# Kernel tuning notes

Measured on AMD Instinct MI355X. Metric: run time of the kernel, lower is better.

The kernel has to match this reference:

```python
"""Hybrid bidirectional encoder block (Hymba-style parallel head groups).

Each layer: sandwich RMSNorm around (a) a token-mixing sub-layer whose single combined
input projection is partitioned into a Hyena order-2 group (bidirectional implicit long
convolution via FFT between short-conv gates) and a differential-attention group (rotary
q/k, two softmax maps per head, learned lambda), concatenated into one output projection;
and (b) a dense squared-ReLU MLP.

Inputs: x (BATCH, SEQ, D_MODEL) float32 plus per-layer parameters stacked on a leading DEPTH axis.
Output: (BATCH, SEQ, D_MODEL).
"""
import math
import jax
import jax.numpy as jnp
from jax import lax

D_MODEL = 1024
BATCH = 8
SEQ = 4096
DEPTH = 1

HYENA_WIDTH = D_MODEL // 2
ATTN_WIDTH = D_MODEL - HYENA_WIDTH
ATTN_HEAD_DIM = 64
ATTN_HEADS = ATTN_WIDTH // (2 * ATTN_HEAD_DIM)
IN_WIDTH = 3 * HYENA_WIDTH + 3 * ATTN_WIDTH
FILTER_EMB_DIM = 33
FILTER_ORDER = 64
FILTER_TARGET = 1e-2
FILTER_FAST_DECAY_PCT = 0.3
FILTER_SLOW_DECAY_PCT = 1.5
D_FF = 4 * D_MODEL
ROPE_THETA = 10000.0
Q_BLOCK = 128
NORM_EPS = 1e-6
SUBLN_EPS = 1e-5


F32 = jnp.float32


def rms_norm(x, gain, eps=NORM_EPS):
    xf = x.astype(F32)
    y = xf * lax.rsqrt(jnp.mean(xf * xf, axis=-1, keepdims=True) + eps)
    return (y * gain.astype(F32)).astype(x.dtype)


def short_conv_centred(u, w, b):
    L = u.shape[1]
    up = jnp.pad(u, ((0, 0), (1, 1), (0, 0)))
    return up[:, 0:L] * w[0] + up[:, 1:L + 1] * w[1] + up[:, 2:L + 2] * w[2] + b


def hyena_positional_features(L):
    bands = (FILTER_EMB_DIM - 1) // 2
    t = jnp.linspace(0.0, 1.0, L, dtype=F32)[:, None]
    w = (2.0 * math.pi / L) * jnp.arange(L, dtype=F32)[:, None]
    f = jnp.linspace(1e-4, bands - 1, bands, dtype=F32)[None, :]
    fw = f * w
    return jnp.concatenate([t, jnp.cos(fw), -jnp.sin(fw)], axis=-1)


def hyena_decay_window(L):
    t = jnp.linspace(0.0, 1.0, L, dtype=F32)[:, None]
    max_decay = math.log(FILTER_TARGET) / FILTER_FAST_DECAY_PCT
    min_decay = math.log(FILTER_TARGET) / FILTER_SLOW_DECAY_PCT
    deltas = jnp.linspace(min_decay, max_decay, HYENA_WIDTH, dtype=F32)[None, :]
    return jnp.exp(-t * jnp.abs(deltas))


def implicit_filters(z, decay, w1, b1, w2, b2, w3, b3, w4, freq):
    freq = freq.astype(F32)
    h = jnp.sin(freq * (z @ w1.astype(F32) + b1.astype(F32)))
    h = jnp.sin(freq * (h @ w2.astype(F32) + b2.astype(F32)))
    h = jnp.sin(freq * (h @ w3.astype(F32) + b3.astype(F32)))
    h = (h @ w4.astype(F32)).reshape(z.shape[0], 2, HYENA_WIDTH)
    h = h * decay[:, None, :]
    return h[:, 0], h[:, 1]


def fft_conv(u, h):
    L = u.shape[1]
    n = 2 * L
    uf = jnp.fft.rfft(u, n=n, axis=1)
    hf = jnp.fft.rfft(h, n=n, axis=0)
    return jnp.fft.irfft(uf * hf[None], n=n, axis=1)[:, :L]


def bidirectional_long_conv(u, h_fwd, h_bwd, bias):
    u32 = u.astype(F32)
    y_fwd = fft_conv(u32, h_fwd)
    y_bwd = jnp.flip(fft_conv(jnp.flip(u32, axis=1), h_bwd), axis=1)
    return y_fwd + y_bwd + u32 * bias.astype(F32)


def hyena_mixer(u, conv_w, conv_b, h_fwd, h_bwd, filt_bias):
    u = short_conv_centred(u, conv_w, conv_b)
    x0, x1, v = jnp.split(u, 3, axis=-1)
    y = bidirectional_long_conv(v * x1, h_fwd, h_bwd, filt_bias)
    return (y * x0.astype(F32)).astype(u.dtype)


def rope_tables(L):
    inv = ROPE_THETA ** (-jnp.arange(0, ATTN_HEAD_DIM, 2, dtype=F32) / ATTN_HEAD_DIM)
    ang = jnp.arange(L, dtype=F32)[:, None] * inv[None, :]
    ang = jnp.concatenate([ang, ang], axis=-1)
    return jnp.cos(ang), jnp.sin(ang)


def apply_rope(x, cos, sin):
    x = x.astype(F32)
    x1, x2 = jnp.split(x, 2, axis=-1)
    rot = jnp.concatenate([-x2, x1], axis=-1)
    return x * cos[None, :, None, None, :] + rot * sin[None, :, None, None, :]


def differential_attention(q, k, v, lam):
    B, S = q.shape[0], q.shape[1]
    nb = S // Q_BLOCK
    qb = q.reshape(B, nb, Q_BLOCK, ATTN_HEADS, 2, ATTN_HEAD_DIM).transpose(1, 0, 3, 4, 2, 5)
    kt = k.transpose(0, 2, 3, 1, 4)
    vt = v.astype(F32).transpose(0, 2, 1, 3)

    def block(q_blk):
        s = jnp.einsum('bhcqd,bhcsd->bhcqs', q_blk, kt)
        p = jax.nn.softmax(s, axis=-1)
        w = p[:, :, 0] - lam * p[:, :, 1]
        return jnp.einsum('bhqs,bhse->bhqe', w, vt)

    o = lax.map(block, qb)
    return o.transpose(1, 0, 3, 2, 4).reshape(B, S, ATTN_HEADS, 2 * ATTN_HEAD_DIM)


def setup_inputs(seed: int = 0) -> dict:
    key = jax.random.key(seed)
    ks = jax.random.split(key, 32)

    def nrm(k, shape, std):
        return std * jax.random.normal(k, shape, F32)

    def gain(k, n):
        return 1.0 + nrm(k, (DEPTH, n), 0.01)

    return {
        'x': jax.random.normal(ks[0], (BATCH, SEQ, D_MODEL), F32),
        'attn_pre_gain': gain(ks[1], D_MODEL),
        'attn_post_gain': gain(ks[2], D_MODEL),
        'w_in': nrm(ks[3], (DEPTH, D_MODEL, IN_WIDTH), D_MODEL ** -0.5),
        'conv_w': nrm(ks[4], (DEPTH, 3, 3 * HYENA_WIDTH), 3 ** -0.5),
        'conv_b': nrm(ks[5], (DEPTH, 3 * HYENA_WIDTH), 0.02),
        'filt_w1': nrm(ks[6], (DEPTH, FILTER_EMB_DIM, FILTER_ORDER), FILTER_EMB_DIM ** -0.5),
        'filt_b1': nrm(ks[7], (DEPTH, FILTER_ORDER), 0.1),
        'filt_w2': nrm(ks[8], (DEPTH, FILTER_ORDER, FILTER_ORDER), FILTER_ORDER ** -0.5),
        'filt_b2': nrm(ks[9], (DEPTH, FILTER_ORDER), 0.1),
        'filt_w3': nrm(ks[10], (DEPTH, FILTER_ORDER, FILTER_ORDER), FILTER_ORDER ** -0.5),
        'filt_b3': nrm(ks[11], (DEPTH, FILTER_ORDER), 0.1),
        'filt_w4': nrm(ks[12], (DEPTH, FILTER_ORDER, 2 * HYENA_WIDTH), 0.02),
        'filt_freq': 1.0 + nrm(ks[13], (DEPTH, FILTER_ORDER), 0.01),
        'filt_bias': nrm(ks[14], (DEPTH, HYENA_WIDTH), 1.0),
        'lam_q1': nrm(ks[15], (DEPTH, ATTN_HEAD_DIM), 0.1),
        'lam_k1': nrm(ks[16], (DEPTH, ATTN_HEAD_DIM), 0.1),
        'lam_q2': nrm(ks[17], (DEPTH, ATTN_HEAD_DIM), 0.1),
        'lam_k2': nrm(ks[18], (DEPTH, ATTN_HEAD_DIM), 0.1),
        'subln_gain': gain(ks[19], 2 * ATTN_HEAD_DIM),
        'w_out': nrm(ks[20], (DEPTH, HYENA_WIDTH + ATTN_WIDTH, D_MODEL), (HYENA_WIDTH + ATTN_WIDTH) ** -0.5),
        'mlp_pre_gain': gain(ks[21], D_MODEL),
        'mlp_post_gain': gain(ks[22], D_MODEL),
        'w_up': nrm(ks[23], (DEPTH, D_MODEL, D_FF), D_MODEL ** -0.5),
        'w_down': nrm(ks[24], (DEPTH, D_FF, D_MODEL), D_FF ** -0.5),
    }


def reference(x, attn_pre_gain, attn_post_gain, w_in, conv_w, conv_b, filt_w1, filt_b1, filt_w2, filt_b2,
              filt_w3, filt_b3, filt_w4, filt_freq, filt_bias, lam_q1, lam_k1, lam_q2, lam_k2, subln_gain,
              w_out, mlp_pre_gain, mlp_post_gain, w_up, w_down):
    B, S, _ = x.shape
    z = hyena_positional_features(S)
    decay = hyena_decay_window(S)
    cos, sin = rope_tables(S)
    scale = ATTN_HEAD_DIM ** -0.5
    for l in range(DEPTH):
        h = rms_norm(x, attn_pre_gain[l])
        proj = h @ w_in[l]
        u_hy = proj[..., :3 * HYENA_WIDTH]
        q, k, v = jnp.split(proj[..., 3 * HYENA_WIDTH:], 3, axis=-1)

        h_fwd, h_bwd = implicit_filters(z, decay, filt_w1[l], filt_b1[l], filt_w2[l], filt_b2[l],
                                        filt_w3[l], filt_b3[l], filt_w4[l], filt_freq[l])
        y_hy = hyena_mixer(u_hy, conv_w[l], conv_b[l], h_fwd, h_bwd, filt_bias[l])

        q = apply_rope(q.reshape(B, S, ATTN_HEADS, 2, ATTN_HEAD_DIM), cos, sin) * scale
        k = apply_rope(k.reshape(B, S, ATTN_HEADS, 2, ATTN_HEAD_DIM), cos, sin)
        v = v.reshape(B, S, ATTN_HEADS, 2 * ATTN_HEAD_DIM)
        lam_init = 0.8 - 0.6 * math.exp(-0.3 * l)
        lam = (jnp.exp(jnp.sum(lam_q1[l].astype(F32) * lam_k1[l].astype(F32)))
               - jnp.exp(jnp.sum(lam_q2[l].astype(F32) * lam_k2[l].astype(F32))) + lam_init)
        o = differential_attention(q, k, v, lam)
        o = rms_norm(o, subln_gain[l], SUBLN_EPS) * (1.0 - lam_init)
        y_attn = o.reshape(B, S, ATTN_WIDTH).astype(x.dtype)

        mix = jnp.concatenate([y_hy, y_attn], axis=-1) @ w_out[l]
        x = x + rms_norm(mix, attn_post_gain[l])

        h = rms_norm(x, mlp_pre_gain[l])
        y = jnp.square(jax.nn.relu(h @ w_up[l])) @ w_down[l]
        x = x + rms_norm(y, mlp_post_gain[l])
    return x
```

## Files before the change

### kernel.hip

```cpp
#include <hip/hip_runtime.h>
#include <hip/hip_cooperative_groups.h>
#include <cstdio>
#include <cstdint>
#include <cmath>
namespace cg = cooperative_groups;
#ifndef MK_COOP
#define MK_COOP 1
#endif
namespace pg8 {
#define PG8_LAS __attribute__((address_space(3)))
typedef unsigned short bf16_t;
typedef short bf16x8 __attribute__((ext_vector_type(8)));
typedef float f32x4 __attribute__((ext_vector_type(4)));
typedef unsigned u32x4 __attribute__((ext_vector_type(4)));
constexpr int BM = 256, BK = 64, HALF = 128, HTB = HALF * BK * 2  , STAGE_BYTES = 8 * HTB, NXCD = 8, WGM = 8;

__host__ __device__ __forceinline__ int lds_byte(int r, int c) { const int st = (r >> 4) * 2 + (c >> 5), rr = r & 15, cc = c & 31, ob = rr * 64 + cc * 2; return st * 1024 + (ob ^ (((ob >> 9) & 1) << 5)); }
__host__ __device__ __forceinline__ void stage_rc(int b, int& R, int& C) { const int st = b / 1024, sb = b % 1024, swz = sb ^ (((sb >> 9) & 1) << 5); R = (st >> 1) * 16 + swz / 64; C = (st & 1) * 32 + (swz % 64) / 2; }
__host__ __device__ __forceinline__ int perm32(int rho) { const int n = rho >> 4, i = rho & 15; return 8 * (i >> 2) + 4 * n + (i & 3); }

struct Unit { int pm, pn; };
struct Gemm { const bf16_t* A; const bf16_t* Bt; int M, N, K; };

struct StaticOrder {
    int nM, nN, nwg, G, c;
    __host__ __device__ void init(int M, int N, int G_, int c_) { nM = M / BM; nN = N / BM; nwg = nM * nN; G = G_; c = c_; }
    __host__ __device__ bool next(int i, Unit& u) const {
        const long L = (long)i * G + c; if (L >= nwg) return false;
        int wgid = (int)L; { const int q = nwg / NXCD, r = nwg % NXCD, xcd = wgid % NXCD, off = wgid / NXCD; wgid = (xcd < r ? xcd * (q + 1) : r * (q + 1) + (xcd - r) * q) + off; }
        const int nig = WGM * nN, gid = wgid / nig, fm = gid * WGM, gsz = (nM - fm) < WGM ? (nM - fm) : WGM;
        u.pm = fm + ((wgid % nig) % gsz); u.pn = (wgid % nig) / gsz; return true;
    }
    __device__ __forceinline__ void a_ready(const Unit&) const {}
    __device__ __forceinline__ void done(const Unit&) const {}
};

__device__ __forceinline__ unsigned cvt_pk_bf16(float lo, float hi) { unsigned r; asm volatile("v_cvt_pk_bf16_f32 %0, %1, %2" : "=v"(r) : "v"(lo), "v"(hi)); return r; }
typedef float f32x2 __attribute__((ext_vector_type(2)));
typedef float f32x2 __attribute__((ext_vector_type(2)));
template <int ACT> struct EpiBf16 {
    static constexpr bool PERM = true, AFTER_DRAIN = false;
    bf16_t* O; int ldc;
    __device__ __forceinline__ void operator()(const f32x4 (&acc)[2][2][4][2], const Unit& u, int wr, int wc, int fr, int fq) const {
        const int row0 = u.pm * BM + wr * 64 + fr; const int col0 = u.pn * BM + wc * 32 + 8 * fq;
#pragma unroll
        for (int ai = 0; ai < 2; ++ai)
#pragma unroll
            for (int m = 0; m < 4; ++m) { bf16_t* rowp = O + (size_t)(row0 + ai * HALF + m * 16) * ldc + col0;
#pragma unroll
                for (int bj = 0; bj < 2; ++bj) { f32x4 v0 = acc[ai][bj][m][0], v1 = acc[ai][bj][m][1];
                    if (ACT == 1) {
#pragma unroll
                        for (int j = 0; j < 4; ++j) { float a = v0[j] > 0.f ? v0[j] : 0.f; v0[j] = a * a; float b = v1[j] > 0.f ? v1[j] : 0.f; v1[j] = b * b; } }
                    u32x4 w; w.x = cvt_pk_bf16(v0[0], v0[1]); w.y = cvt_pk_bf16(v0[2], v0[3]); w.z = cvt_pk_bf16(v1[0], v1[1]); w.w = cvt_pk_bf16(v1[2], v1[3]);
                    *(u32x4*)(rowp + bj * HALF) = w; } }
    }
};
struct EpiRope {
    static constexpr bool PERM = true, AFTER_DRAIN = false;
    bf16_t* O; int ldc; const float* rope; float qscale;
    __device__ __forceinline__ void operator()(const f32x4 (&acc)[2][2][4][2], const Unit& u, int wr, int wc, int fr, int fq) const {
        const int row0 = u.pm * BM + wr * 64 + fr; const int col0 = u.pn * BM + wc * 32 + 8 * fq;
        const int g = (wc & 1) * 4 + fq;
        const float sc = (u.pn < 2) ? qscale : 1.0f;
#pragma unroll
        for (int ai = 0; ai < 2; ++ai)
#pragma unroll
            for (int m = 0; m < 4; ++m) { const int row = row0 + ai * HALF + m * 16; const int pos = row & 4095;
                const f32x4 cs0 = *(const f32x4*)(rope + (size_t)pos * 64 + 8 * g), cs1 = *(const f32x4*)(rope + (size_t)pos * 64 + 8 * g + 4);
                const float c[4] = {cs0[0], cs0[2], cs1[0], cs1[2]}, s[4] = {cs0[1], cs0[3], cs1[1], cs1[3]};
                bf16_t* rowp = O + (size_t)row * ldc + col0;
#pragma unroll
                for (int bj = 0; bj < 2; ++bj) { const f32x4 lo = acc[ai][bj][m][0], hi = acc[ai][bj][m][1]; float ol[4], oh[4];
#pragma unroll
                    for (int j = 0; j < 4; ++j) { ol[j] = (lo[j] * c[j] - hi[j] * s[j]) * sc; oh[j] = (hi[j] * c[j] + lo[j] * s[j]) * sc; }
                    u32x4 w; w.x = cvt_pk_bf16(ol[0], ol[1]); w.y = cvt_pk_bf16(ol[2], ol[3]); w.z = cvt_pk_bf16(oh[0], oh[1]); w.w = cvt_pk_bf16(oh[2], oh[3]);
                    *(u32x4*)(rowp + bj * HALF) = w; } }
    }
};
template <class Epi, class Sched, bool ALIGN_EPI = false, bool SP2 = false>
__device__ __forceinline__ void gemm_phase(PG8_LAS unsigned char* lds, const Gemm g, const Sched& S, const Epi& E) {
    const int tid = threadIdx.x, wid = __builtin_amdgcn_readfirstlane(tid >> 6), lane = tid & 63, wr = wid >> 2, wc = wid & 3, fr = lane & 15, fq = lane >> 4;
    const int K = g.K, nt = K / BK;
    unsigned voffA[2], voffB[2];
#pragma unroll
    for (int i = 0; i < 2; ++i) { int R, C; stage_rc(tid * 16 + i * 8192, R, C); const int Rb = Epi::PERM ? ((R & ~31) + perm32(R & 31)) : R;
        voffA[i] = (unsigned)(R * K + C) * 2u; voffB[i] = (unsigned)(Rb * K + C) * 2u; }
    const size_t kstep = (size_t)(BK * 2);
    const size_t hstep = (size_t)HALF * K * 2;
    const size_t tstep = 2 * hstep;
    const unsigned ldsw = (unsigned)wid * 1024u;
    const int aoff = lds_byte(wr * 64 + fr, fq * 8), boff = lds_byte(wc * 32 + fr, fq * 8);
// ... 107 lines not shown
constexpr int BATCH = 8, SEQ = 4096, DM = 1024, MTOK = BATCH * SEQ, HYW = 512, NIN = 3072, DFF = 4096;
constexpr int NWAVES = 8, NTHR = 512;
constexpr float NORM_EPS = 1e-6f, SUBLN_EPS = 1e-5f;
constexpr float QSCALE = 0.125f * 1.4426950408889634f;
constexpr int HRLEN = 8224;
constexpr size_t MiB = 1u << 20;
constexpr size_t WS_WIN = 0, WS_WOUT = 6 * MiB, WS_WUP = 8 * MiB, WS_WDOWN = 16 * MiB;
constexpr size_t WS_HR = 24 * MiB;
constexpr size_t WS_ROPE = 33 * MiB;
constexpr size_t WS_CTL = 34 * MiB, CTL_BYTES = 16384;
constexpr size_t WS_XN = 40 * MiB;
constexpr size_t WS_MO = 104 * MiB;
constexpr size_t WS_YT = 168 * MiB;
constexpr size_t WS_UVT = 200 * MiB;
constexpr size_t WS_QK = 328 * MiB;
constexpr size_t WS_MIX = 392 * MiB;
constexpr size_t WS_H = 200 * MiB;
constexpr size_t WS_END = 456 * MiB;
constexpr int LDS_BYTES = 135168;

#define LAS __attribute__((address_space(3)))
typedef unsigned short bf16;
typedef unsigned u32x4 __attribute__((ext_vector_type(4)));
typedef unsigned u32x2 __attribute__((ext_vector_type(2)));
typedef float f32x4 __attribute__((ext_vector_type(4)));
typedef float f32x16 __attribute__((ext_vector_type(16)));
typedef short bf16x8 __attribute__((ext_vector_type(8)));
typedef short s16x4 __attribute__((ext_vector_type(4)));

__device__ __forceinline__ unsigned f2bf(float f) { unsigned u = __builtin_bit_cast(unsigned, f); return (u + 0x7fffu + ((u >> 16) & 1u)) >> 16; }
// ... 84 lines not shown
            for (int p = 0; p < 16; ++p) { const float hv = HA[p * 64 + k]; af[p] += hv * wf; ab[p] += hv * wb; } }
        const float min_decay = -4.605170185988091f / 1.5f, max_decay = -4.605170185988091f / 0.3f;
        const float adelta = fabsf(min_decay + (float)c * ((max_decay - min_decay) / 511.0f));
        bf16* hr = HR + (size_t)c * HRLEN;
#pragma unroll
        for (int p = 0; p < 16; ++p) { const int pos = t0 + p; const float tl = (float)pos * (1.0f / (float)(SEQ - 1)); const float dec = expf(-tl * adelta);
            const float vf = af[p] * dec, vb = ab[p] * dec;
            if (pos == 0) hr[4096] = (bf16)f2bf(vf + vb + fbias[c]);
            else { hr[4096 - pos] = (bf16)f2bf(vf); hr[4096 + pos] = (bf16)f2bf(vb); } }
        if (pg == 0) { hr[0] = 0; for (int i = 8192; i < HRLEN; ++i) hr[i] = 0; }
    }
    __syncthreads();
}

namespace att {
constexpr int KP = 272, VP = 136, KBUF = 64 * KP, VBUF = 128 * VP, STG = KBUF + VBUF;
constexpr int NT = SEQ / 64;
__device__ __forceinline__ void unit(LAS unsigned char* lds, const bf16* QK, const bf16* UVT, bf16* MIX, const float* sgain, float lam, int b, int h, int qb) {
    const int tid = threadIdx.x, lane = tid & 63, r32 = lane & 31, hi = lane >> 5; const int wid = __builtin_amdgcn_readfirstlane(tid >> 6);
    const int qsub = wid & 3, c = wid >> 2;
    const size_t rowbase = (size_t)b * SEQ; const int q0 = qb * 128 + qsub * 32;
    bf16x8 qr[4];
    { const bf16* qp = QK + (rowbase + q0 + r32) * 1024 + h * 128 + c * 64 + hi * 8;
#pragma unroll
      for (int ds = 0; ds < 4; ++ds) qr[ds] = *(const bf16x8*)(qp + ds * 16); }
    const bf16* gk[2]; const bf16* gv[2]; int lk[2], lv[2];
#pragma unroll
    for (int i = 0; i < 2; ++i) { const int id = tid + NTHR * i; const int kr = id >> 4, kc = id & 15; const int ve = id >> 3, vc = id & 7;
        gk[i] = QK + (rowbase + kr) * 1024 + 512 + h * 128 + kc * 8; lk[i] = kr * KP + kc * 16;
        gv[i] = UVT + (size_t)(1536 + h * 128 + ve) * MTOK + rowbase + vc * 8; lv[i] = KBUF + ve * VP + vc * 16; }
    u32x4 pk[2], pv[2];
#pragma unroll
    for (int i = 0; i < 2; ++i) { pk[i] = *(const u32x4*)gk[i]; pv[i] = *(const u32x4*)gv[i]; }
#pragma unroll
    for (int i = 0; i < 2; ++i) { *(LAS u32x4*)(lds + lk[i]) = pk[i]; *(LAS u32x2*)(lds + lv[i]) = (u32x2){pv[i].x, pv[i].y}; *(LAS u32x2*)(lds + lv[i] + 8) = (u32x2){pv[i].z, pv[i].w}; }
    __syncthreads();
    f32x16 o[4];
#pragma unroll
    for (int e = 0; e < 4; ++e) o[e] = (f32x16){};
    float mref = -1e30f, lsum = 0.f;
    for (int t = 0; t < NT; ++t) {
        LAS unsigned char* st = lds + (t & 1) * STG;
        LAS unsigned char* nx = lds + ((t + 1) & 1) * STG;
        const bool more = (t + 1 < NT);
        if (more) {
#pragma unroll
            for (int i = 0; i < 2; ++i) { pk[i] = *(const u32x4*)(gk[i] + (size_t)(t + 1) * 64 * 1024); pv[i] = *(const u32x4*)(gv[i] + (size_t)(t + 1) * 64); } }
        f32x16 s0 = (f32x16){}, s1 = (f32x16){};
        { const LAS unsigned char* kb = st + r32 * KP + c * 128 + hi * 16;
#pragma unroll
          for (int ds = 0; ds < 4; ++ds) { const bf16x8 a0 = *(const LAS bf16x8*)(kb + ds * 32), a1 = *(const LAS bf16x8*)(kb + 32 * KP + ds * 32);
              s0 = __builtin_amdgcn_mfma_f32_32x32x16_bf16(a0, qr[ds], s0, 0, 0, 0); s1 = __builtin_amdgcn_mfma_f32_32x32x16_bf16(a1, qr[ds], s1, 0, 0, 0); } }
        float mx = fmaxf(s0[0], s1[0]);
#pragma unroll
        for (int r = 1; r < 16; ++r) mx = fmaxf(mx, fmaxf(s0[r], s1[r]));
        mx = fmaxf(mx, swap_hi(mx));
        if (__any(mx > mref + 8.0f)) { const float mnew = fmaxf(mref, mx); const float al = __builtin_amdgcn_exp2f(mref - mnew);
#pragma unroll
            for (int e = 0; e < 4; ++e)
#pragma unroll
                for (int r = 0; r < 16; ++r) o[e][r] *= al;
            lsum *= al; mref = mnew; }
        float ps = 0.f;
#pragma unroll
        for (int r = 0; r < 16; ++r) { s0[r] = __builtin_amdgcn_exp2f(s0[r] - mref); s1[r] = __builtin_amdgcn_exp2f(s1[r] - mref); ps += s0[r] + s1[r]; }
        lsum += ps;
        { const LAS unsigned char* vb = st + KBUF + r32 * VP + hi * 8;
#pragma unroll
          for (int ks = 0; ks < 4; ++ks) { u32x4 pw;
              if (ks < 2) { const int bs = 8 * (ks & 1); pw.x = cvtpk(s0[bs], s0[bs + 1]); pw.y = cvtpk(s0[bs + 2], s0[bs + 3]); pw.z = cvtpk(s0[bs + 4], s0[bs + 5]); pw.w = cvtpk(s0[bs + 6], s0[bs + 7]); }
              else { const int bs = 8 * (ks & 1); pw.x = cvtpk(s1[bs], s1[bs + 1]); pw.y = cvtpk(s1[bs + 2], s1[bs + 3]); pw.z = cvtpk(s1[bs + 4], s1[bs + 5]); pw.w = cvtpk(s1[bs + 6], s1[bs + 7]); }
              const bf16x8 pb = __builtin_bit_cast(bf16x8, pw);
#pragma unroll
              for (int e = 0; e < 4; ++e) { const u32x2 v0 = *(const LAS u32x2*)(vb + e * 32 * VP + ks * 32), v1 = *(const LAS u32x2*)(vb + e * 32 * VP + ks * 32 + 16);
                  const bf16x8 va = __builtin_bit_cast(bf16x8, (u32x4){v0.x, v0.y, v1.x, v1.y});
                  o[e] = __builtin_amdgcn_mfma_f32_32x32x16_bf16(va, pb, o[e], 0, 0, 0); } } }
        if (more) {
#pragma unroll
            for (int i = 0; i < 2; ++i) { *(LAS u32x4*)(nx + lk[i]) = pk[i]; *(LAS u32x2*)(nx + lv[i]) = (u32x2){pv[i].x, pv[i].y}; *(LAS u32x2*)(nx + lv[i] + 8) = (u32x2){pv[i].z, pv[i].w}; } }
        __syncthreads();
    }
    lsum += swap_hi(lsum);
    const float sc = (c == 0) ? (1.0f / lsum) : (lam / lsum);
    LAS float* X = (LAS float*)lds + qsub * (128 * 32);
    if (c == 1) {
#pragma unroll
        for (int e = 0; e < 4; ++e)
#pragma unroll
            for (int r = 0; r < 16; ++r) { const int ee = 32 * e + (r & 3) + 8 * (r >> 2) + 4 * hi; X[ee * 32 + r32] = o[e][r] * sc; } }
    __syncthreads();
    if (c == 0) { float ss = 0.f;
#pragma unroll
        for (int e = 0; e < 4; ++e)
#pragma unroll
            for (int r = 0; r < 16; ++r) { const int ee = 32 * e + (r & 3) + 8 * (r >> 2) + 4 * hi; const float v = o[e][r] * sc - X[ee * 32 + r32]; o[e][r] = v; ss += v * v; }
        ss += swap_hi(ss);
        const float rs = (1.0f / sqrtf(ss * (1.0f / 128.0f) + SUBLN_EPS)) * 0.8f;
        bf16* op = MIX + (rowbase + q0 + r32) * 1024 + 512 + h * 128;
#pragma unroll
        for (int e = 0; e < 4; ++e)
#pragma unroll
            for (int q4 = 0; q4 < 4; ++q4) { const int ee = 32 * e + 8 * q4 + 4 * hi; const f32x4 g = *(const f32x4*)(sgain + ee);
                u32x2 w; w.x = cvtpk(o[e][4 * q4] * rs * g.x, o[e][4 * q4 + 1] * rs * g.y); w.y = cvtpk(o[e][4 * q4 + 2] * rs * g.z, o[e][4 * q4 + 3] * rs * g.w);
                *(u32x2*)(op + ee) = w; } }
    __syncthreads();
}
}

namespace hy {
constexpr int UP = 264, UBUF = 32 * UP * 2, HRB = HRLEN * 2;
constexpr int NCH = 17;
// ... 126 lines not shown
        }
    }
    __syncthreads();
}

__global__ void __launch_bounds__(NTHR, 2) fwd_kernel(Args a) {
    extern __shared__ __attribute__((aligned(16))) unsigned char lds_raw[];
    LAS unsigned char* lds = (LAS unsigned char*)lds_raw;
    const int tid = threadIdx.x, lane = tid & 63; const int wave = __builtin_amdgcn_readfirstlane(tid >> 6);
    const int G = gridDim.x, bx = blockIdx.x;
    const int gw = bx * NWAVES + wave, NGW = G * NWAVES;
    unsigned char* ws = a.ws;
    bf16* Win_t = (bf16*)(ws + WS_WIN); bf16* Wout_t = (bf16*)(ws + WS_WOUT); bf16* Wup_t = (bf16*)(ws + WS_WUP); bf16* Wdown_t = (bf16*)(ws + WS_WDOWN);
    bf16* HR = (bf16*)(ws + WS_HR); float* ROPE = (float*)(ws + WS_ROPE);
    bf16* XN = (bf16*)(ws + WS_XN); bf16* MO = (bf16*)(ws + WS_MO); bf16* YT = (bf16*)(ws + WS_YT); bf16* UVT = (bf16*)(ws + WS_UVT);
    bf16* QK = (bf16*)(ws + WS_QK); bf16* MIX = (bf16*)(ws + WS_MIX); bf16* HB = (bf16*)(ws + WS_H);
    const float* x = a.in[0];
    const int lo = a.ph_lo, hi_ph = a.ph_hi;
#if MK_COOP
    cg::grid_group grid = cg::this_grid();
    volatile LAS unsigned* bst = (volatile LAS unsigned*)(lds + 131072 + 64);
    if (tid < 4) bst[tid] = 0u;
    __syncthreads();
    XcdBarrier xbar = xcd_barrier_post((unsigned*)(ws + WS_CTL), bst);
#define SEAM(k) do { if (lo <= (k) && (k) + 1 < hi_ph) { if ((k) == 0) grid.sync(); else xcd_barrier(xbar); } } while (0)
#else
#define SEAM(k) do { } while (0)
#endif
#ifndef PHMASK
#define PHMASK 0x1ff
#endif
#define IN(k) (((PHMASK >> (k)) & 1) && lo <= (k) && (k) < hi_ph)

    if (IN(0)) {
        LAS float* scr = (LAS float*)(lds + wave * 16384);
        constexpr int I_IN = (DM / 64) * (NIN / 32), I_OUT = (DM / 64) * (DM / 32), I_UP = (DM / 64) * (DFF / 32), I_DN = (DFF / 64) * (DM / 32);
        for (int it = gw; it < I_IN + I_OUT + I_UP + I_DN; it += NGW) { int r = it;
            if (r < I_IN) { p0_transpose_item<true>(a.in[3], DM, NIN, Win_t, scr, r, lane); continue; } r -= I_IN;
            if (r < I_OUT) { p0_transpose_item<false>(a.in[20], DM, DM, Wout_t, scr, r, lane); continue; } r -= I_OUT;
            if (r < I_UP) { p0_transpose_item<false>(a.in[23], DM, DFF, Wup_t, scr, r, lane); continue; } r -= I_UP;
            p0_transpose_item<false>(a.in[24], DFF, DM, Wdown_t, scr, r, lane); }
        for (int m = gw; m < MTOK; m += NGW) rms_row_to_bf16(x + (size_t)m * DM, a.in[1], XN + (size_t)m * DM, lane);
        for (int i = bx * NTHR + tid; i < SEQ * 32; i += G * NTHR) { const int pos = i >> 5, k = i & 31;
            const float inv = exp2f(-(float)(2 * k) * (13.287712379549449f / 64.0f)); const float ang = (float)pos * inv;
            ROPE[2 * i] = cosf(ang); ROPE[2 * i + 1] = sinf(ang); }
        __syncthreads();
        for (int pg = bx; pg < SEQ / 16; pg += G) filter_item(lds, a, HR, pg, tid);
    }
    SEAM(0);
    if (IN(1)) {
        { pg8::Gemm g{Win_t, XN, 2048, MTOK, DM}; pg8::StaticOrder S; S.init(2048, MTOK, G, bx);
          pg8::EpiBf16<0> E{UVT, MTOK};
          pg8::gemm_phase<pg8::EpiBf16<0>, pg8::StaticOrder, true, true>(lds, g, S, E); }
        { pg8::Gemm g{XN, Win_t + (size_t)2048 * DM, MTOK, 1024, DM}; pg8::StaticOrder S; S.init(MTOK, 1024, G, bx);
          pg8::EpiRope E{QK, 1024, ROPE, QSCALE};
          pg8::gemm_phase<pg8::EpiRope, pg8::StaticOrder, true, true>(lds, g, S, E); }
    }
    SEAM(1);
    if (IN(2)) {
        float lam;
        { const float p1 = a.in[15][lane] * a.in[16][lane], p2 = a.in[17][lane] * a.in[18][lane];
          lam = expf(wave_sum(p1)) - expf(wave_sum(p2)) + 0.2f; }
#ifndef DUP_ATT
#define DUP_ATT 1
#endif
#ifndef DUP_HY
#define DUP_HY 1
#endif
        for (int rep = 0; rep < DUP_ATT; ++rep)
        for (int u = bx; u < 1024; u += G) { const int bh = (u & 7) + 8 * (u >> 8), qb = (u >> 3) & 31;
            att::unit(lds, QK, UVT, MIX, a.in[19], lam, bh >> 2, bh & 3, qb); }
        for (int rep = 0; rep < DUP_HY; ++rep)
        for (int c = bx; c < HYW; c += G) hy::channel(lds, UVT, HR, a.in[4], a.in[5], YT, c);
    }
    SEAM(2);
    if (IN(3)) {
        LAS unsigned short* scr = (LAS unsigned short*)(lds + wave * 16384);
        for (int it = gw; it < 8 * (MTOK / 64); it += NGW) { const int ct = it & 7, mt = it >> 3; const int c0 = 64 * ct, m0 = 64 * mt;
#pragma unroll
            for (int i = 0; i < 8; ++i) { const int cc = 8 * i + (lane >> 3), mch = lane & 7; const u32x4 v = *(const u32x4*)(YT + (size_t)(c0 + cc) * MTOK + m0 + 8 * mch);
                LAS unsigned* d = (LAS unsigned*)(scr + cc * 66 + 8 * mch); d[0] = v.x; d[1] = v.y; d[2] = v.z; d[3] = v.w; }
            LDS_WAIT(); asm volatile("" ::: "memory");
#pragma unroll
            for (int i = 0; i < 8; ++i) { const int mm = 8 * i + (lane >> 3), cch = lane & 7; const LAS unsigned short* s = scr + (8 * cch) * 66 + mm;
                u32x4 o; o.x = (unsigned)s[0] | ((unsigned)s[66] << 16); o.y = (unsigned)s[2 * 66] | ((unsigned)s[3 * 66] << 16);
                o.z = (unsigned)s[4 * 66] | ((unsigned)s[5 * 66] << 16); o.w = (unsigned)s[6 * 66] | ((unsigned)s[7 * 66] << 16);
                *(u32x4*)(MIX + (size_t)(m0 + mm) * 1024 + c0 + 8 * cch) = o; }
            LDS_WAIT(); asm volatile("" ::: "memory"); }
        __syncthreads();
    }
    SEAM(3);
    if (IN(4)) {
        pg8::Gemm g{MIX, Wout_t, MTOK, DM, DM}; pg8::StaticOrder S; S.init(MTOK, DM, G, bx);
        pg8::EpiBf16<0> E{MO, DM};
        pg8::gemm_phase<pg8::EpiBf16<0>, pg8::StaticOrder, true, true>(lds, g, S, E);
    }
    SEAM(4);
    if (IN(5)) {
        const f32x4* gp = (const f32x4*)a.in[2] + lane; const f32x4* gm = (const f32x4*)a.in[21] + lane;
        for (int m = gw; m < MTOK; m += NGW) {
            const f32x4* xr = (const f32x4*)(x + (size_t)m * DM) + lane; const u32x2* mr = (const u32x2*)(MO + (size_t)m * DM) + lane;
            f32x4 v[4], y[4]; float s = 0.f;
#pragma unroll
            for (int j = 0; j < 4; ++j) { v[j] = xr[64 * j]; const u32x2 w = mr[64 * j]; y[j] = (f32x4){bflo(w.x), bfhi(w.x), bflo(w.y), bfhi(w.y)};
                s += (y[j].x * y[j].x + y[j].y * y[j].y) + (y[j].z * y[j].z + y[j].w * y[j].w); }
            const float r = 1.0f / sqrtf(wave_sum(s) * (1.f / DM) + NORM_EPS); float s2 = 0.f;
            f32x4* orow = (f32x4*)(a.out + (size_t)m * DM) + lane;
#pragma unroll
            for (int j = 0; j < 4; ++j) { const f32x4 g = gp[64 * j]; v[j] = v[j] + y[j] * r * g; orow[64 * j] = v[j];
                s2 += (v[j].x * v[j].x + v[j].y * v[j].y) + (v[j].z * v[j].z + v[j].w * v[j].w); }
            const float r2 = 1.0f / sqrtf(wave_sum(s2) * (1.f / DM) + NORM_EPS);
            unsigned long long* o8 = (unsigned long long*)(XN + (size_t)m * DM) + lane;
#pragma unroll
            for (int j = 0; j < 4; ++j) { const f32x4 g = gm[64 * j];
                o8[64 * j] = (unsigned long long)pk2(v[j].x * r2 * g.x, v[j].y * r2 * g.y) | ((unsigned long long)pk2(v[j].z * r2 * g.z, v[j].w * r2 * g.w) << 32); }
        }
    }
    SEAM(5);
    if (IN(6)) {
        pg8::Gemm g{XN, Wup_t, MTOK, DFF, DM}; pg8::StaticOrder S; S.init(MTOK, DFF, G, bx);
        pg8::EpiBf16<1> E{HB, DFF};
        pg8::gemm_phase<pg8::EpiBf16<1>, pg8::StaticOrder, true, true>(lds, g, S, E);
    }
    SEAM(6);
    if (IN(7)) {
        pg8::Gemm g{HB, Wdown_t, MTOK, DM, DFF}; pg8::StaticOrder S; S.init(MTOK, DM, G, bx);
        pg8::EpiBf16<0> E{MO, DM};
        pg8::gemm_phase<pg8::EpiBf16<0>, pg8::StaticOrder, true, true>(lds, g, S, E);
    }
    SEAM(7);
    if (IN(8)) {
        const f32x4* gp = (const f32x4*)a.in[22] + lane;
        for (int m = gw; m < MTOK; m += NGW) {
            f32x4* orow = (f32x4*)(a.out + (size_t)m * DM) + lane; const u32x2* mr = (const u32x2*)(MO + (size_t)m * DM) + lane;
// ... 42 lines not shown
```

Baseline: 1.749 ms.

## Write K and V in attention-tiled layouts and restructure attention pipeline

The input-projection epilogues now write K (after rope) and V straight into per-(batch, head, 64-token tile) contiguous buffers. Each attention tile load therefore becomes one linear 16 KB chunk instead of strided row gathers. The attention inner loop is rewritten with Q staged in LDS, triple-buffered V, and the P·V product for one wave group deferred by a tile to overlap with the next QK^T, plus sched barriers and setprio hints. It also skips the max subtraction when logits stay small and adds debug repeat macros for phases. The risks are scattered epilogue writes, higher LDS use, and numerical edge cases in the no-rescale fast path.

```diff
diff --git a/kernel.hip b/kernel.hip
--- a/kernel.hip
+++ b/kernel.hip
@@ -38,6 +38,7 @@
 __device__ __forceinline__ unsigned cvt_pk_bf16(float lo, float hi) { unsigned r; asm volatile("v_cvt_pk_bf16_f32 %0, %1, %2" : "=v"(r) : "v"(lo), "v"(hi)); return r; }
 typedef float f32x2 __attribute__((ext_vector_type(2)));
 typedef float f32x2 __attribute__((ext_vector_type(2)));
+typedef unsigned u32x2 __attribute__((ext_vector_type(2)));
 template <int ACT> struct EpiBf16 {
     static constexpr bool PERM = true, AFTER_DRAIN = false;
     bf16_t* O; int ldc;
@@ -58,7 +59,7 @@
 };
 struct EpiRope {
     static constexpr bool PERM = true, AFTER_DRAIN = false;
-    bf16_t* O; int ldc; const float* rope; float qscale;
+    bf16_t* Q; bf16_t* KT; const float* rope; float qscale;
     __device__ __forceinline__ void operator()(const f32x4 (&acc)[2][2][4][2], const Unit& u, int wr, int wc, int fr, int fq) const {
         const int row0 = u.pm * BM + wr * 64 + fr; const int col0 = u.pn * BM + wc * 32 + 8 * fq;
         const int g = (wc & 1) * 4 + fq;
@@ -69,13 +70,35 @@
             for (int m = 0; m < 4; ++m) { const int row = row0 + ai * HALF + m * 16; const int pos = row & 4095;
                 const f32x4 cs0 = *(const f32x4*)(rope + (size_t)pos * 64 + 8 * g), cs1 = *(const f32x4*)(rope + (size_t)pos * 64 + 8 * g + 4);
                 const float c[4] = {cs0[0], cs0[2], cs1[0], cs1[2]}, s[4] = {cs0[1], cs0[3], cs1[1], cs1[3]};
-                bf16_t* rowp = O + (size_t)row * ldc + col0;
+                bf16_t* rowp;
+                if (u.pn < 2) rowp = Q + (size_t)row * 512 + col0;
+                else { const int ck = col0 - 512, hh = ck >> 7, cc = ck & 127; rowp = KT + ((size_t)(((row >> 12) * 4 + hh) * 64 + (pos >> 6)) * 8192 + (pos & 63) * 128 + cc); }
 #pragma unroll
                 for (int bj = 0; bj < 2; ++bj) { const f32x4 lo = acc[ai][bj][m][0], hi = acc[ai][bj][m][1]; float ol[4], oh[4];
 #pragma unroll
                     for (int j = 0; j < 4; ++j) { ol[j] = (lo[j] * c[j] - hi[j] * s[j]) * sc; oh[j] = (hi[j] * c[j] + lo[j] * s[j]) * sc; }
                     u32x4 w; w.x = cvt_pk_bf16(ol[0], ol[1]); w.y = cvt_pk_bf16(ol[2], ol[3]); w.z = cvt_pk_bf16(oh[0], oh[1]); w.w = cvt_pk_bf16(oh[2], oh[3]);
-                    *(u32x4*)(rowp + bj * HALF) = w; } }
+                    *(u32x4*)(rowp + ((u.pn < 2) ? bj * HALF : bj * (64 * 8192))) = w; } }
+    }
+};
+struct EpiUV {
+    static constexpr bool PERM = true, AFTER_DRAIN = false;
+    bf16_t* UT; bf16_t* VT;
+    __device__ __forceinline__ void operator()(const f32x4 (&acc)[2][2][4][2], const Unit& u, int wr, int wc, int fr, int fq) const {
+        const int row0 = u.pm * BM + wr * 64 + fr; const int col0 = u.pn * BM + wc * 32 + 8 * fq;
+#pragma unroll
+        for (int ai = 0; ai < 2; ++ai)
+#pragma unroll
+            for (int m = 0; m < 4; ++m) { const int row = row0 + ai * HALF + m * 16;
+#pragma unroll
+                for (int bj = 0; bj < 2; ++bj) { const int col = col0 + bj * HALF; bf16_t* p;
+                    if (u.pm < 6) p = UT + (size_t)row * 32768 + col;
+                    else { const int ev = row - 1536, hh = ev >> 7, ee = ev & 127, bb = col >> 12, pos = col & 4095;
+                        p = VT + ((size_t)((bb * 4 + hh) * 64 + (pos >> 6)) * 8192 + ee * 64 + (pos & 48) + ((pos & 8) >> 1)); }
+                    const f32x4 v0 = acc[ai][bj][m][0], v1 = acc[ai][bj][m][1];
+                    u32x4 w; w.x = cvt_pk_bf16(v0[0], v0[1]); w.y = cvt_pk_bf16(v0[2], v0[3]); w.z = cvt_pk_bf16(v1[0], v1[1]); w.w = cvt_pk_bf16(v1[2], v1[3]);
+                    if (u.pm < 6) *(u32x4*)p = w;
+                    else { *(u32x2*)p = (u32x2){w.x, w.y}; *(u32x2*)(p + 8) = (u32x2){w.z, w.w}; } } }
     }
 };
 template <class Epi, class Sched, bool ALIGN_EPI = false, bool SP2 = false>
@@ -213,6 +236,8 @@
 constexpr size_t WS_YT = 168 * MiB;
 constexpr size_t WS_UVT = 200 * MiB;
 constexpr size_t WS_QK = 328 * MiB;
+constexpr size_t WS_KT = 360 * MiB;
+constexpr size_t WS_VT = 296 * MiB;
 constexpr size_t WS_MIX = 392 * MiB;
 constexpr size_t WS_H = 200 * MiB;
 constexpr size_t WS_END = 456 * MiB;
@@ -327,73 +352,107 @@
 }
 
 namespace att {
-constexpr int KP = 272, VP = 136, KBUF = 64 * KP, VBUF = 128 * VP, STG = KBUF + VBUF;
+constexpr int KP = 272, VP = 144, KBUF = 64 * KP, VBUF = 128 * VP, VOFF = 2 * KBUF;
 constexpr int NT = SEQ / 64;
-__device__ __forceinline__ void unit(LAS unsigned char* lds, const bf16* QK, const bf16* UVT, bf16* MIX, const float* sgain, float lam, int b, int h, int qb) {
+__device__ __forceinline__ float max3(float a, float b, float c) { return fmaxf(fmaxf(a, b), c); }
+__device__ __forceinline__ float fadd_s(float a, float b) { float r; asm("v_add_f32_e32 %0, %1, %2" : "=v"(r) : "v"(a), "v"(b)); return r; }
+#define SBAR() __builtin_amdgcn_sched_barrier(0)
+__device__ __forceinline__ void v_load(bf16x8 (&vf)[4], const LAS unsigned char* vb, int ks) {
+#pragma unroll
+    for (int e = 0; e < 4; ++e) vf[e] = *(const LAS bf16x8*)(vb + e * 32 * VP + ks * 32);
+}
+__device__ __forceinline__ void pv_tile(f32x16 (&o)[4], const u32x4 (&P)[4], bf16x8 (&vf0)[4], const LAS unsigned char* vb) {
+    bf16x8 vf1[4];
+#pragma unroll
+    for (int ks = 0; ks < 4; ++ks) { const bf16x8 pb = __builtin_bit_cast(bf16x8, P[ks]);
+        if (ks == 0 || ks == 2) v_load(vf1, vb, ks + 1); else if (ks == 1) v_load(vf0, vb, 2);
+        SBAR(); __builtin_amdgcn_s_setprio(1);
+#pragma unroll
+        for (int e = 0; e < 4; ++e) o[e] = __builtin_amdgcn_mfma_f32_32x32x16_bf16((ks & 1) ? vf1[e] : vf0[e], pb, o[e], 0, 0, 0);
+        __builtin_amdgcn_s_setprio(0); SBAR(); }
+}
+__device__ __forceinline__ float xhalf_max(float v) { auto rr = __builtin_amdgcn_permlane32_swap(__float_as_uint(v), __float_as_uint(v), false, false); return fmaxf(__uint_as_float(rr[0]), __uint_as_float(rr[1])); }
+__device__ __forceinline__ float xhalf_sum(float v) { auto rr = __builtin_amdgcn_permlane32_swap(__float_as_uint(v), __float_as_uint(v), false, false); return __uint_as_float(rr[0]) + __uint_as_float(rr[1]); }
+constexpr int QOFF = 2 * KBUF + 3 * VBUF;
+#define ATT_SLOT(T, PKW, PVW, PKL, PVL) do { const int t = (T); \
+        const LAS unsigned char* kst = lds + (t & 1) * KBUF; \
+        bf16x8 vf0[4]; \
+        if (c == 1 && t > 0) { v_load(vf0, lds + VOFF + vprev + voff, 0); pv_tile(o, P, vf0, lds + VOFF + vprev + voff); } \
+        if (t + 1 < NT && VAR != 4) { _Pragma("unroll") for (int i = 0; i < 2; ++i) { PKL[i] = *(const u32x4*)(gk[i] + (size_t)(t + 1) * 8192); PVL[i] = *(const u32x4*)(gv[i] + (size_t)(t + 1) * 8192); } } \
+        SBAR(); \
+        f32x16 s0, s1; \
+        { const LAS unsigned char* kb = kst + r32 * KP + c * 128 + hi * 16; const LAS unsigned char* qb_ = lds + QOFF + wid * 4096 + lane * 16; \
+          bf16x8 ka[4], kc2[4], qa[2], qc[2]; \
+          qa[0] = *(const LAS bf16x8*)(qb_); qa[1] = *(const LAS bf16x8*)(qb_ + 1024); \
+          ka[0] = *(const LAS bf16x8*)(kb); ka[1] = *(const LAS bf16x8*)(kb + 32 * KP); ka[2] = *(const LAS bf16x8*)(kb + 32); ka[3] = *(const LAS bf16x8*)(kb + 32 * KP + 32); \
+          SBAR(); \
+          qc[0] = *(const LAS bf16x8*)(qb_ + 2048); qc[1] = *(const LAS bf16x8*)(qb_ + 3072); \
+          kc2[0] = *(const LAS bf16x8*)(kb + 64); kc2[1] = *(const LAS bf16x8*)(kb + 32 * KP + 64); kc2[2] = *(const LAS bf16x8*)(kb + 96); kc2[3] = *(const LAS bf16x8*)(kb + 32 * KP + 96); \
+          __builtin_amdgcn_s_setprio(1); s0 = __builtin_amdgcn_mfma_f32_32x32x16_bf16(ka[0], qa[0], zero16, 0, 0, 0); s1 = __builtin_amdgcn_mfma_f32_32x32x16_bf16(ka[1], qa[0], zero16, 0, 0, 0); \
+          s0 = __builtin_amdgcn_mfma_f32_32x32x16_bf16(ka[2], qa[1], s0, 0, 0, 0); s1 = __builtin_amdgcn_mfma_f32_32x32x16_bf16(ka[3], qa[1], s1, 0, 0, 0); \
+          SBAR(); \
+          s0 = __builtin_amdgcn_mfma_f32_32x32x16_bf16(kc2[0], qc[0], s0, 0, 0, 0); s1 = __builtin_amdgcn_mfma_f32_32x32x16_bf16(kc2[1], qc[0], s1, 0, 0, 0); \
+          s0 = __builtin_amdgcn_mfma_f32_32x32x16_bf16(kc2[2], qc[1], s0, 0, 0, 0); s1 = __builtin_amdgcn_mfma_f32_32x32x16_bf16(kc2[3], qc[1], s1, 0, 0, 0); __builtin_amdgcn_s_setprio(0); } \
+        if (c == 0) v_load(vf0, lds + VOFF + vcur + voff, 0); \
+        SBAR(); \
+        float mx = max3(s0[0], s1[0], s0[1]); \
+        mx = max3(mx, s1[1], s0[2]); mx = max3(mx, s1[2], s0[3]); mx = max3(mx, s1[3], s0[4]); mx = max3(mx, s1[4], s0[5]); \
+        mx = max3(mx, s1[5], s0[6]); mx = max3(mx, s1[6], s0[7]); mx = max3(mx, s1[7], s0[8]); mx = max3(mx, s1[8], s0[9]); \
+        mx = max3(mx, s1[9], s0[10]); mx = max3(mx, s1[10], s0[11]); mx = max3(mx, s1[11], s0[12]); mx = max3(mx, s1[12], s0[13]); \
+        mx = max3(mx, s1[13], s0[14]); mx = max3(mx, s1[14], s0[15]); mx = fmaxf(mx, s1[15]); \
+        mx = xhalf_max(mx); \
+        if (t == 0) { if (__any(fabsf(mx) > 8.0f)) { mref = mx; gen = true; } } \
+        else if (__any(mx > mref + 8.0f)) { const float mnew = fmaxf(mx, mref); const float al = __builtin_amdgcn_exp2f(mref - mnew); \
+            _Pragma("unroll") for (int e = 0; e < 4; ++e) _Pragma("unroll") for (int r = 0; r < 16; ++r) o[e][r] *= al; \
+            lsum *= al; mref = mnew; gen = true; } \
+        float ps0 = 0.f, ps1 = 0.f; \
+        if (gen) { _Pragma("unroll") for (int r = 0; r < 16; ++r) { s0[r] = __builtin_amdgcn_exp2f(s0[r] - mref); s1[r] = __builtin_amdgcn_exp2f(s1[r] - mref); ps0 += s0[r]; ps0 += s1[r]; } } \
+        else { _Pragma("unroll") for (int r = 0; r < 16; ++r) { s0[r] = __builtin_amdgcn_exp2f(s0[r]); s1[r] = __builtin_amdgcn_exp2f(s1[r]); ps0 += s0[r]; ps0 += s1[r]; } } \
+        lsum += ps0 + ps1; \
+        P[0] = (u32x4){cvtpk(s0[0], s0[1]), cvtpk(s0[2], s0[3]), cvtpk(s0[4], s0[5]), cvtpk(s0[6], s0[7])}; \
+        P[1] = (u32x4){cvtpk(s0[8], s0[9]), cvtpk(s0[10], s0[11]), cvtpk(s0[12], s0[13]), cvtpk(s0[14], s0[15])}; \
+        P[2] = (u32x4){cvtpk(s1[0], s1[1]), cvtpk(s1[2], s1[3]), cvtpk(s1[4], s1[5]), cvtpk(s1[6], s1[7])}; \
+        P[3] = (u32x4){cvtpk(s1[8], s1[9]), cvtpk(s1[10], s1[11]), cvtpk(s1[12], s1[13]), cvtpk(s1[14], s1[15])}; \
+        if (c == 0) pv_tile(o, P, vf0, lds + VOFF + vcur + voff); \
+        if (t + 1 < NT && VAR != 4) { LAS unsigned char* kn = lds + ((t + 1) & 1) * KBUF; LAS unsigned char* vn = lds + vnext; \
+            _Pragma("unroll") for (int i = 0; i < 2; ++i) { *(LAS u32x4*)(kn + lk[i]) = PKW[i]; *(LAS u32x4*)(vn + lv[i]) = PVW[i]; } } \
+        { const int tmp = vprev; vprev = vcur; vcur = vnext; vnext = tmp; } \
+        if (VAR != 3) __syncthreads(); \
+    } while (0)
+template <int VAR> __device__ __forceinline__ void unit(LAS unsigned char* lds, const bf16* QK, const bf16* KT, const bf16* VT, bf16* MIX, const float* sgain, float lam, int b, int h, int qb) {
     const int tid = threadIdx.x, lane = tid & 63, r32 = lane & 31, hi = lane >> 5; const int wid = __builtin_amdgcn_readfirstlane(tid >> 6);
     const int qsub = wid & 3, c = wid >> 2;
     const size_t rowbase = (size_t)b * SEQ; const int q0 = qb * 128 + qsub * 32;
-    bf16x8 qr[4];
-    { const bf16* qp = QK + (rowbase + q0 + r32) * 1024 + h * 128 + c * 64 + hi * 8;
-#pragma unroll
-      for (int ds = 0; ds < 4; ++ds) qr[ds] = *(const bf16x8*)(qp + ds * 16); }
+    { const bf16* qp = QK + (rowbase + q0 + r32) * 512 + h * 128 + c * 64 + hi * 8;
+#pragma unroll
+      for (int ds = 0; ds < 4; ++ds) *(LAS bf16x8*)(lds + QOFF + wid * 4096 + ds * 1024 + lane * 16) = *(const bf16x8*)(qp + ds * 16); }
     const bf16* gk[2]; const bf16* gv[2]; int lk[2], lv[2];
 #pragma unroll
     for (int i = 0; i < 2; ++i) { const int id = tid + NTHR * i; const int kr = id >> 4, kc = id & 15; const int ve = id >> 3, vc = id & 7;
-        gk[i] = QK + (rowbase + kr) * 1024 + 512 + h * 128 + kc * 8; lk[i] = kr * KP + kc * 16;
-        gv[i] = UVT + (size_t)(1536 + h * 128 + ve) * MTOK + rowbase + vc * 8; lv[i] = KBUF + ve * VP + vc * 16; }
-    u32x4 pk[2], pv[2];
-#pragma unroll
-    for (int i = 0; i < 2; ++i) { pk[i] = *(const u32x4*)gk[i]; pv[i] = *(const u32x4*)gv[i]; }
-#pragma unroll
-    for (int i = 0; i < 2; ++i) { *(LAS u32x4*)(lds + lk[i]) = pk[i]; *(LAS u32x2*)(lds + lv[i]) = (u32x2){pv[i].x, pv[i].y}; *(LAS u32x2*)(lds + lv[i] + 8) = (u32x2){pv[i].z, pv[i].w}; }
+        gk[i] = KT + (size_t)(b * 4 + h) * 64 * 8192 + id * 8; lk[i] = kr * KP + kc * 16;
+        gv[i] = VT + (size_t)(b * 4 + h) * 64 * 8192 + id * 8; lv[i] = VOFF + ve * VP + vc * 16; }
+    u32x4 pkA[2], pvA[2];
+#pragma unroll
+    for (int i = 0; i < 2; ++i) { pkA[i] = *(const u32x4*)gk[i]; pvA[i] = *(const u32x4*)gv[i]; }
+#pragma unroll
+    for (int i = 0; i < 2; ++i) { *(LAS u32x4*)(lds + lk[i]) = pkA[i]; *(LAS u32x4*)(lds + lv[i]) = pvA[i]; }
     __syncthreads();
     f32x16 o[4];
 #pragma unroll
     for (int e = 0; e < 4; ++e) o[e] = (f32x16){};
-    float mref = -1e30f, lsum = 0.f;
-    for (int t = 0; t < NT; ++t) {
-        LAS unsigned char* st = lds + (t & 1) * STG;
-        LAS unsigned char* nx = lds + ((t + 1) & 1) * STG;
-        const bool more = (t + 1 < NT);
-        if (more) {
-#pragma unroll
-            for (int i = 0; i < 2; ++i) { pk[i] = *(const u32x4*)(gk[i] + (size_t)(t + 1) * 64 * 1024); pv[i] = *(const u32x4*)(gv[i] + (size_t)(t + 1) * 64); } }
-        f32x16 s0 = (f32x16){}, s1 = (f32x16){};
-        { const LAS unsigned char* kb = st + r32 * KP + c * 128 + hi * 16;
-#pragma unroll
-          for (int ds = 0; ds < 4; ++ds) { const bf16x8 a0 = *(const LAS bf16x8*)(kb + ds * 32), a1 = *(const LAS bf16x8*)(kb + 32 * KP + ds * 32);
-              s0 = __builtin_amdgcn_mfma_f32_32x32x16_bf16(a0, qr[ds], s0, 0, 0, 0); s1 = __builtin_amdgcn_mfma_f32_32x32x16_bf16(a1, qr[ds], s1, 0, 0, 0); } }
-        float mx = fmaxf(s0[0], s1[0]);
-#pragma unroll
-        for (int r = 1; r < 16; ++r) mx = fmaxf(mx, fmaxf(s0[r], s1[r]));
-        mx = fmaxf(mx, swap_hi(mx));
-        if (__any(mx > mref + 8.0f)) { const float mnew = fmaxf(mref, mx); const float al = __builtin_amdgcn_exp2f(mref - mnew);
-#pragma unroll
-            for (int e = 0; e < 4; ++e)
-#pragma unroll
-                for (int r = 0; r < 16; ++r) o[e][r] *= al;
-            lsum *= al; mref = mnew; }
-        float ps = 0.f;
-#pragma unroll
-        for (int r = 0; r < 16; ++r) { s0[r] = __builtin_amdgcn_exp2f(s0[r] - mref); s1[r] = __builtin_amdgcn_exp2f(s1[r] - mref); ps += s0[r] + s1[r]; }
-        lsum += ps;
-        { const LAS unsigned char* vb = st + KBUF + r32 * VP + hi * 8;
-#pragma unroll
-          for (int ks = 0; ks < 4; ++ks) { u32x4 pw;
-              if (ks < 2) { const int bs = 8 * (ks & 1); pw.x = cvtpk(s0[bs], s0[bs + 1]); pw.y = cvtpk(s0[bs + 2], s0[bs + 3]); pw.z = cvtpk(s0[bs + 4], s0[bs + 5]); pw.w = cvtpk(s0[bs + 6], s0[bs + 7]); }
-              else { const int bs = 8 * (ks & 1); pw.x = cvtpk(s1[bs], s1[bs + 1]); pw.y = cvtpk(s1[bs + 2], s1[bs + 3]); pw.z = cvtpk(s1[bs + 4], s1[bs + 5]); pw.w = cvtpk(s1[bs + 6], s1[bs + 7]); }
-              const bf16x8 pb = __builtin_bit_cast(bf16x8, pw);
-#pragma unroll
-              for (int e = 0; e < 4; ++e) { const u32x2 v0 = *(const LAS u32x2*)(vb + e * 32 * VP + ks * 32), v1 = *(const LAS u32x2*)(vb + e * 32 * VP + ks * 32 + 16);
-                  const bf16x8 va = __builtin_bit_cast(bf16x8, (u32x4){v0.x, v0.y, v1.x, v1.y});
-                  o[e] = __builtin_amdgcn_mfma_f32_32x32x16_bf16(va, pb, o[e], 0, 0, 0); } } }
-        if (more) {
-#pragma unroll
-            for (int i = 0; i < 2; ++i) { *(LAS u32x4*)(nx + lk[i]) = pk[i]; *(LAS u32x2*)(nx + lv[i]) = (u32x2){pv[i].x, pv[i].y}; *(LAS u32x2*)(nx + lv[i] + 8) = (u32x2){pv[i].z, pv[i].w}; } }
-        __syncthreads();
-    }
-    lsum += swap_hi(lsum);
+    const f32x16 zero16 = (f32x16){};
+    float mref = 0.f, lsum = 0.f; bool gen = false;
+    u32x4 P[4];
+#pragma unroll
+    for (int ks = 0; ks < 4; ++ks) P[ks] = (u32x4){0u, 0u, 0u, 0u};
+    int vcur = 0, vprev = 2 * VBUF, vnext = VBUF;
+    const int voff = r32 * VP + hi * 16;
+    for (int tt = 0; tt < NT; ++tt) {
+        ATT_SLOT(tt, pkA, pvA, pkA, pvA);
+    }
+    if (c == 1) { bf16x8 vf0[4]; v_load(vf0, lds + VOFF + vprev + voff, 0); pv_tile(o, P, vf0, lds + VOFF + vprev + voff); }
+    __syncthreads();
+    lsum = xhalf_sum(lsum);
     const float sc = (c == 0) ? (1.0f / lsum) : (lam / lsum);
     LAS float* X = (LAS float*)lds + qsub * (128 * 32);
     if (c == 1) {
@@ -407,7 +466,7 @@
         for (int e = 0; e < 4; ++e)
 #pragma unroll
             for (int r = 0; r < 16; ++r) { const int ee = 32 * e + (r & 3) + 8 * (r >> 2) + 4 * hi; const float v = o[e][r] * sc - X[ee * 32 + r32]; o[e][r] = v; ss += v * v; }
-        ss += swap_hi(ss);
+        ss = xhalf_sum(ss);
         const float rs = (1.0f / sqrtf(ss * (1.0f / 128.0f) + SUBLN_EPS)) * 0.8f;
         bf16* op = MIX + (rowbase + q0 + r32) * 1024 + 512 + h * 128;
 #pragma unroll
@@ -564,7 +623,7 @@
     bf16* Win_t = (bf16*)(ws + WS_WIN); bf16* Wout_t = (bf16*)(ws + WS_WOUT); bf16* Wup_t = (bf16*)(ws + WS_WUP); bf16* Wdown_t = (bf16*)(ws + WS_WDOWN);
     bf16* HR = (bf16*)(ws + WS_HR); float* ROPE = (float*)(ws + WS_ROPE);
     bf16* XN = (bf16*)(ws + WS_XN); bf16* MO = (bf16*)(ws + WS_MO); bf16* YT = (bf16*)(ws + WS_YT); bf16* UVT = (bf16*)(ws + WS_UVT);
-    bf16* QK = (bf16*)(ws + WS_QK); bf16* MIX = (bf16*)(ws + WS_MIX); bf16* HB = (bf16*)(ws + WS_H);
+    bf16* QK = (bf16*)(ws + WS_QK); bf16* KT = (bf16*)(ws + WS_KT); bf16* VT = (bf16*)(ws + WS_VT); bf16* MIX = (bf16*)(ws + WS_MIX); bf16* HB = (bf16*)(ws + WS_H);
     const float* x = a.in[0];
     const int lo = a.ph_lo, hi_ph = a.ph_hi;
 #if MK_COOP
@@ -582,7 +641,10 @@
 #endif
 #define IN(k) (((PHMASK >> (k)) & 1) && lo <= (k) && (k) < hi_ph)
 
-    if (IN(0)) {
+#ifndef DUP_P0
+#define DUP_P0 1
+#endif
+    if (IN(0)) for (int rep0 = 0; rep0 < DUP_P0; ++rep0) {
         LAS float* scr = (LAS float*)(lds + wave * 16384);
         constexpr int I_IN = (DM / 64) * (NIN / 32), I_OUT = (DM / 64) * (DM / 32), I_UP = (DM / 64) * (DFF / 32), I_DN = (DFF / 64) * (DM / 32);
         for (int it = gw; it < I_IN + I_OUT + I_UP + I_DN; it += NGW) { int r = it;
@@ -598,12 +660,15 @@
         for (int pg = bx; pg < SEQ / 16; pg += G) filter_item(lds, a, HR, pg, tid);
     }
     SEAM(0);
-    if (IN(1)) {
+#ifndef DUP_P1
+#define DUP_P1 1
+#endif
+    if (IN(1)) for (int rep1 = 0; rep1 < DUP_P1; ++rep1) {
         { pg8::Gemm g{Win_t, XN, 2048, MTOK, DM}; pg8::StaticOrder S; S.init(2048, MTOK, G, bx);
-          pg8::EpiBf16<0> E{UVT, MTOK};
-          pg8::gemm_phase<pg8::EpiBf16<0>, pg8::StaticOrder, true, true>(lds, g, S, E); }
+          pg8::EpiUV E{UVT, VT};
+          pg8::gemm_phase<pg8::EpiUV, pg8::StaticOrder, true, true>(lds, g, S, E); }
         { pg8::Gemm g{XN, Win_t + (size_t)2048 * DM, MTOK, 1024, DM}; pg8::StaticOrder S; S.init(MTOK, 1024, G, bx);
-          pg8::EpiRope E{QK, 1024, ROPE, QSCALE};
+          pg8::EpiRope E{QK, KT, ROPE, QSCALE};
           pg8::gemm_phase<pg8::EpiRope, pg8::StaticOrder, true, true>(lds, g, S, E); }
     }
     SEAM(1);
@@ -617,14 +682,22 @@
 #ifndef DUP_HY
 #define DUP_HY 1
 #endif
-        for (int rep = 0; rep < DUP_ATT; ++rep)
+#ifndef ATT_VAR
+#define ATT_VAR 0
+#endif
         for (int u = bx; u < 1024; u += G) { const int bh = (u & 7) + 8 * (u >> 8), qb = (u >> 3) & 31;
-            att::unit(lds, QK, UVT, MIX, a.in[19], lam, bh >> 2, bh & 3, qb); }
+            att::unit<0>(lds, QK, KT, VT, MIX, a.in[19], lam, bh >> 2, bh & 3, qb); }
+        if (DUP_ATT > 1)
+        for (int u = bx; u < 1024; u += G) { const int bh = (u & 7) + 8 * (u >> 8), qb = (u >> 3) & 31;
+            att::unit<ATT_VAR>(lds, QK, KT, VT, MO, a.in[19], lam, bh >> 2, bh & 3, qb); }
         for (int rep = 0; rep < DUP_HY; ++rep)
         for (int c = bx; c < HYW; c += G) hy::channel(lds, UVT, HR, a.in[4], a.in[5], YT, c);
     }
     SEAM(2);
-    if (IN(3)) {
+#ifndef DUP_P3
+#define DUP_P3 1
+#endif
+    if (IN(3)) for (int rep3 = 0; rep3 < DUP_P3; ++rep3) {
         LAS unsigned short* scr = (LAS unsigned short*)(lds + wave * 16384);
         for (int it = gw; it < 8 * (MTOK / 64); it += NGW) { const int ct = it & 7, mt = it >> 3; const int c0 = 64 * ct, m0 = 64 * mt;
 #pragma unroll
@@ -646,7 +719,10 @@
         pg8::gemm_phase<pg8::EpiBf16<0>, pg8::StaticOrder, true, true>(lds, g, S, E);
     }
     SEAM(4);
-    if (IN(5)) {
+#ifndef DUP_P5
+#define DUP_P5 1
+#endif
+    if (IN(5)) for (int rep5 = 0; rep5 < DUP_P5; ++rep5) {
         const f32x4* gp = (const f32x4*)a.in[2] + lane; const f32x4* gm = (const f32x4*)a.in[21] + lane;
         for (int m = gw; m < MTOK; m += NGW) {
             const f32x4* xr = (const f32x4*)(x + (size_t)m * DM) + lane; const u32x2* mr = (const u32x2*)(MO + (size_t)m * DM) + lane;
@@ -667,7 +743,10 @@
         }
     }
     SEAM(5);
-    if (IN(6)) {
+#ifndef DUP_P6
+#define DUP_P6 1
+#endif
+    if (IN(6)) for (int rep6 = 0; rep6 < DUP_P6; ++rep6) {
         pg8::Gemm g{XN, Wup_t, MTOK, DFF, DM}; pg8::StaticOrder S; S.init(MTOK, DFF, G, bx);
         pg8::EpiBf16<1> E{HB, DFF};
         pg8::gemm_phase<pg8::EpiBf16<1>, pg8::StaticOrder, true, true>(lds, g, S, E);
```

After: 1.679 ms. 4.0% less time.
